# Kernel optimization log

Measured on AMD Instinct MI355X. Metric: run time of the kernel, lower is better.

## Reference

```python
"""Hybrid autoregressive decoder trunk (DEPTH layers), all mixing causal.

Per layer:
  x += 0.5 * SwiGLU_1(RMSNorm(x))                                   macaron first half-step
  h  = RMSNorm(x); [q/k/v all groups | gates] = h @ w_in              single combined input projection
  A  = dilated sliding-window attention, 3 head groups (128,1),(512,4),(2048,16),
       partial rotary, group outputs merged by softmax-denominator weights
  B  = stick-breaking attention (no softmax, no positional encoding, strictly causal)
  x += w_out( sigmoid(g_A) * (A @ w_proj_dil) + sigmoid(g_B) * (B @ w_proj_sb) )
  x += 0.5 * SwiGLU_2(RMSNorm(x))                                   macaron second half-step
final RMSNorm.

Input  x: (BATCH, SEQ, D_MODEL) float32; per-layer parameters stacked on a leading DEPTH axis.
Output  : (BATCH, SEQ, D_MODEL).
"""
import jax, jax.numpy as jnp
from jax import lax

D_MODEL = 1024
BATCH = 4
SEQ = 4096
DEPTH = 2

HEAD_DIM = 64
N_HEADS_TOTAL = D_MODEL // HEAD_DIM
N_SB_HEADS = N_HEADS_TOTAL // 4
DIL_GROUPS = ((128, 1), (512, 4), (2048, 16))
N_DIL_GROUPS = len(DIL_GROUPS)
HEADS_PER_GROUP = (N_HEADS_TOTAL - N_SB_HEADS) // N_DIL_GROUPS
N_DIL_HEADS = HEADS_PER_GROUP * N_DIL_GROUPS
D_DIL = N_DIL_HEADS * HEAD_DIM
D_DIL_OUT = HEADS_PER_GROUP * HEAD_DIM
D_SB = N_SB_HEADS * HEAD_DIM
D_IN = 3 * D_DIL + 3 * D_SB + 2 * D_MODEL
D_FF = 128 * ((8 * D_MODEL // 3 + 127) // 128)
ROPE_THETA = 500000.0
ROPE_DIM = HEAD_DIM // 4
Q_BLOCK = 128
RMS_EPS = 1e-6


def rms_norm(x, gain):
    xf = x.astype(jnp.float32)
    xf = xf * lax.rsqrt(jnp.mean(xf * xf, axis=-1, keepdims=True) + RMS_EPS)
    return (xf * gain.astype(jnp.float32)).astype(x.dtype)


def swiglu(x, w_gate, w_up, w_down):
    return (jax.nn.silu(x @ w_gate) * (x @ w_up)) @ w_down


def rope_tables(seq_len):
    pos = jnp.arange(seq_len, dtype=jnp.float32)
    inv_freq = ROPE_THETA ** (-jnp.arange(0, ROPE_DIM, 2, dtype=jnp.float32) / ROPE_DIM)
    ang = pos[:, None] * inv_freq[None, :]
    return jnp.cos(ang), jnp.sin(ang)


def apply_partial_rope(x, cos, sin):
    half = ROPE_DIM // 2
    x1 = x[..., :half]
    x2 = x[..., half:ROPE_DIM]
    c = cos.astype(x.dtype)
    s = sin.astype(x.dtype)
    return jnp.concatenate([x1 * c - x2 * s, x2 * c + x1 * s, x[..., ROPE_DIM:]], axis=-1)


def dilated_window_attention(q, k, v, window, dilation):
    """Causal dilated sliding window: query t reads t, t-d, t-2d, ..., t-window.
    Keys are gathered by stride: positions with equal residue mod d form a sub-sequence,
    inside which the pattern is a banded causal window of span = window/d steps.
    q,k,v: (B, H, T, dh). Returns output (B, H, T, dh) float32 and log-denominator (B, H, T)."""
    B, H, T, dh = q.shape
    span = window // dilation
    unit = span * dilation
    t_pad = -(-T // unit) * unit
    n_sub = t_pad // dilation
    n_blk = n_sub // span

    def to_blocks(a):
        a = jnp.pad(a, ((0, 0), (0, 0), (0, t_pad - T), (0, 0)))
        a = a.reshape(B, H, n_sub, dilation, dh).transpose(0, 1, 3, 2, 4)
        return a.reshape(B, H, dilation, n_blk, span, dh)

    qb, kb, vb = to_blocks(q), to_blocks(k), to_blocks(v)

    def with_prev(a):
        prev = jnp.pad(a, ((0, 0), (0, 0), (0, 0), (1, 0), (0, 0), (0, 0)))[:, :, :, :-1]
        return jnp.concatenate([prev, a], axis=4)

    kw, vw = with_prev(kb), with_prev(vb)
    s = jnp.einsum('bhrnqd,bhrnkd->bhrnqk', qb, kw).astype(jnp.float32) * (dh ** -0.5)
    qi = jnp.arange(span)[:, None]
    kj = jnp.arange(2 * span)[None, :]
    dist = qi + span - kj
    band = (dist >= 0) & (dist <= span)
    blk = jnp.arange(n_blk)[:, None, None]
    valid = band[None] & ((blk > 0) | (kj >= span)[None])
    s = jnp.where(valid, s, -jnp.inf)
    m = jnp.max(s, axis=-1, keepdims=True)
    p = jnp.exp(s - m)
    denom = jnp.sum(p, axis=-1, keepdims=True)
    o = jnp.einsum('bhrnqk,bhrnkd->bhrnqd', p, vw.astype(jnp.float32)) / denom
    lse = (m + jnp.log(denom))[..., 0]
    o = o.reshape(B, H, dilation, n_sub, dh).transpose(0, 1, 3, 2, 4).reshape(B, H, t_pad, dh)[:, :, :T]
    lse = lse.reshape(B, H, dilation, n_sub).transpose(0, 1, 3, 2).reshape(B, H, t_pad)[:, :, :T]
    return o, lse


def stick_breaking_attention(q, k, v):
    """o_t = sum_{s<t} beta[t,s] prod_{s<j<t} (1 - beta[t,j]) v_s, beta = sigmoid(q.k/sqrt(d)).
    q,k,v: (B, H, T, dh); swept over 128-query blocks. Returns (B, H, T, dh)."""
    B, H, T, dh = q.shape
    n_blk = T // Q_BLOCK
    qb = q.reshape(B, H, n_blk, Q_BLOCK, dh).transpose(2, 0, 1, 3, 4)
    kpos = jnp.arange(T)
    vf = v.astype(jnp.float32)

    def block(args):
        q_blk, b = args
        z = jnp.einsum('bhqd,bhkd->bhqk', q_blk, k).astype(jnp.float32) * (dh ** -0.5)
        qpos = b * Q_BLOCK + jnp.arange(Q_BLOCK)
        past = kpos[None, :] < qpos[:, None]
        log_beta = jax.nn.log_sigmoid(z)
        log_keep = jnp.where(past, jax.nn.log_sigmoid(-z), 0.0)
        after = lax.cumsum(log_keep, axis=3, reverse=True) - log_keep
        w = jnp.where(past, jnp.exp(log_beta + after), 0.0)
        return jnp.einsum('bhqk,bhkd->bhqd', w, vf)

    o = lax.map(block, (qb, jnp.arange(n_blk)))
    return o.transpose(1, 2, 0, 3, 4).reshape(B, H, T, dh).astype(q.dtype)


def hybrid_mixer(h, w_in, w_proj_dil, w_proj_sb, w_out, cos, sin):
    B, T, _ = h.shape
    proj = h @ w_in
    o1 = 3 * D_DIL
    o2 = o1 + 3 * D_SB
    o3 = o2 + D_MODEL
    qkv_d = proj[..., :o1].reshape(B, T, 3, N_DIL_HEADS, HEAD_DIM).transpose(2, 0, 3, 1, 4)
    q_d = apply_partial_rope(qkv_d[0], cos, sin)
    k_d = apply_partial_rope(qkv_d[1], cos, sin)
    v_d = qkv_d[2]
    outs, lses = [], []
    for g, (window, dilation) in enumerate(DIL_GROUPS):
        hs = slice(g * HEADS_PER_GROUP, (g + 1) * HEADS_PER_GROUP)
        o, lse = dilated_window_attention(q_d[:, hs], k_d[:, hs], v_d[:, hs], window, dilation)
        outs.append(o)
        lses.append(lse)
    w_grp = jax.nn.softmax(jnp.stack(lses, axis=0), axis=0)
    o_dil = jnp.sum(w_grp[..., None] * jnp.stack(outs, axis=0), axis=0).astype(h.dtype)
    o_dil = o_dil.transpose(0, 2, 1, 3).reshape(B, T, D_DIL_OUT)
    qkv_s = proj[..., o1:o2].reshape(B, T, 3, N_SB_HEADS, HEAD_DIM).transpose(2, 0, 3, 1, 4)
    o_sb = stick_breaking_attention(qkv_s[0], qkv_s[1], qkv_s[2])
    o_sb = o_sb.transpose(0, 2, 1, 3).reshape(B, T, D_SB)
    gate_dil = jax.nn.sigmoid(proj[..., o2:o3])
    gate_sb = jax.nn.sigmoid(proj[..., o3:])
    y = gate_dil * (o_dil @ w_proj_dil) + gate_sb * (o_sb @ w_proj_sb)
    return y @ w_out


def setup_inputs(seed: int = 0) -> dict:
    key = jax.random.key(seed)
    ks = jax.random.split(key, 16)
    f32 = jnp.float32

    def dense(k, shape, fan_in):
        return jax.random.normal(k, shape, f32) * (fan_in ** -0.5)

    def gain(k, shape):
        return 1.0 + 0.05 * jax.random.normal(k, shape, f32)

    return {
        "x": jax.random.normal(ks[0], (BATCH, SEQ, D_MODEL), f32),
        "norm_ffn1": gain(ks[1], (DEPTH, D_MODEL)),
        "ffn1_w_gate": dense(ks[2], (DEPTH, D_MODEL, D_FF), D_MODEL),
        "ffn1_w_up": dense(ks[3], (DEPTH, D_MODEL, D_FF), D_MODEL),
        "ffn1_w_down": dense(ks[4], (DEPTH, D_FF, D_MODEL), D_FF),
        "norm_mix": gain(ks[5], (DEPTH, D_MODEL)),
        "w_in": dense(ks[6], (DEPTH, D_MODEL, D_IN), D_MODEL),
        "w_proj_dil": dense(ks[7], (DEPTH, D_DIL_OUT, D_MODEL), D_DIL_OUT),
        "w_proj_sb": dense(ks[8], (DEPTH, D_SB, D_MODEL), D_SB),
        "w_out": dense(ks[9], (DEPTH, D_MODEL, D_MODEL), D_MODEL),
        "norm_ffn2": gain(ks[10], (DEPTH, D_MODEL)),
        "ffn2_w_gate": dense(ks[11], (DEPTH, D_MODEL, D_FF), D_MODEL),
        "ffn2_w_up": dense(ks[12], (DEPTH, D_MODEL, D_FF), D_MODEL),
        "ffn2_w_down": dense(ks[13], (DEPTH, D_FF, D_MODEL), D_FF),
        "norm_final": gain(ks[14], (D_MODEL,)),
    }


def reference(x, norm_ffn1, ffn1_w_gate, ffn1_w_up, ffn1_w_down, norm_mix, w_in,
              w_proj_dil, w_proj_sb, w_out, norm_ffn2, ffn2_w_gate, ffn2_w_up,
              ffn2_w_down, norm_final):
    T = x.shape[1]
    cos, sin = rope_tables(T)
    for l in range(DEPTH):
        x = x + 0.5 * swiglu(rms_norm(x, norm_ffn1[l]), ffn1_w_gate[l], ffn1_w_up[l], ffn1_w_down[l])
        x = x + hybrid_mixer(rms_norm(x, norm_mix[l]), w_in[l], w_proj_dil[l], w_proj_sb[l],
                             w_out[l], cos, sin)
        x = x + 0.5 * swiglu(rms_norm(x, norm_ffn2[l]), ffn2_w_gate[l], ffn2_w_up[l], ffn2_w_down[l])
    return rms_norm(x, norm_final)
```

## Files before the change

### kernel.hip

```cpp
#include <hip/hip_runtime.h>
#include <hip/hip_cooperative_groups.h>
#include <cstdio>
#include <cstdint>
namespace cg = cooperative_groups;
namespace pg8 {
#define PG8_LAS __attribute__((address_space(3)))
typedef unsigned short bf16_t;
typedef short bf16x8 __attribute__((ext_vector_type(8)));
typedef float f32x4 __attribute__((ext_vector_type(4)));
typedef unsigned u32x4 __attribute__((ext_vector_type(4)));
constexpr int BM = 256, BK = 64, HALF = 128, HTB = HALF * BK * 2  , STAGE_BYTES = 8 * HTB, NXCD = 8, WGM = 8;

__host__ __device__ __forceinline__ int lds_byte(int r, int c) { const int st = (r >> 4) * 2 + (c >> 5), rr = r & 15, cc = c & 31, ob = rr * 64 + cc * 2; return st * 1024 + (ob ^ (((ob >> 9) & 1) << 5)); }
__host__ __device__ __forceinline__ void stage_rc(int b, int& R, int& C) { const int st = b / 1024, sb = b % 1024, swz = sb ^ (((sb >> 9) & 1) << 5); R = (st >> 1) * 16 + swz / 64; C = (st & 1) * 32 + (swz % 64) / 2; }
__host__ __device__ __forceinline__ int perm32(int rho) { const int n = rho >> 4, i = rho & 15; return 8 * (i >> 2) + 4 * n + (i & 3); }

struct Unit { int pm, pn, ui, sel; };
struct Gemm { const bf16_t* A; const bf16_t* Bt; int M, N, K; const bf16_t* A2 = nullptr; const bf16_t* Bt2 = nullptr; };

struct StaticOrder {
    int nM, nN, nwg, G, c;
    __host__ __device__ void init(int M, int N, int G_, int c_) { nM = M / BM; nN = N / BM; nwg = nM * nN; G = G_; c = c_; }
    __host__ __device__ bool next(int i, Unit& u) const {
        const long L = (long)i * G + c; if (L >= nwg) return false;
        int wgid = (int)L; { const int q = nwg / NXCD, r = nwg % NXCD, xcd = wgid % NXCD, off = wgid / NXCD; wgid = (xcd < r ? xcd * (q + 1) : r * (q + 1) + (xcd - r) * q) + off; }
        const int nig = WGM * nN, gid = wgid / nig, fm = gid * WGM, gsz = (nM - fm) < WGM ? (nM - fm) : WGM;
        u.pm = fm + ((wgid % nig) % gsz); u.pn = (wgid % nig) / gsz; u.ui = i; u.sel = 0; return true;
    }
    __device__ __forceinline__ void a_ready(const Unit&) const {}
    __device__ __forceinline__ void done(const Unit&) const {}
};
struct PairOrder : StaticOrder {
    __host__ __device__ bool next(int i, Unit& u) const { if (i >= 2) return false; if (!StaticOrder::next(0, u)) return false; u.ui = i; u.sel = i; return true; }
};

typedef float f32x2_cv __attribute__((ext_vector_type(2))); typedef __bf16 bf16x2_cv __attribute__((ext_vector_type(2)));
__device__ __forceinline__ unsigned cvt_pk_bf16(float lo, float hi) { const f32x2_cv v = {lo, hi}; const bf16x2_cv b = __builtin_convertvector(v, bf16x2_cv); return __builtin_bit_cast(unsigned, b); }
typedef unsigned u32x2 __attribute__((ext_vector_type(2)));
constexpr float LOG2E = 1.4426950408889634f;
constexpr int RSL_UNITS = 8;
__device__ __forceinline__ float row_rstd(const float* ssqp, int r) {
    const f32x4* p = (const f32x4*)(ssqp + (size_t)r * 16);
    const f32x4 a = p[0], b = p[1], c = p[2], d = p[3];
    const float s = (((a[0] + a[1]) + (a[2] + a[3])) + ((b[0] + b[1]) + (b[2] + b[3]))) + (((c[0] + c[1]) + (c[2] + c[3])) + ((d[0] + d[1]) + (d[2] + d[3])));
    return __builtin_amdgcn_rsqf(s * (1.0f / 1024.0f) + 1e-6f);
}
__device__ __forceinline__ float bf2f(unsigned short b) { return __uint_as_float(((unsigned)b) << 16); }
struct EpiSwiglu {
    static constexpr bool PERM = true, AFTER_DRAIN = false, HAS_INIT = false;
    bf16_t* H; const float* ssqp; const PG8_LAS float* rsl;
    __device__ __forceinline__ void operator()(const f32x4 (&acc)[2][2][4][2], const Unit& u, int wr, int wc, int fr, int fq) const {
        const int row0 = u.pm * BM + wr * 64 + fr, col0 = u.pn * 128 + wc * 32 + 8 * fq;
#pragma unroll
        for (int ai = 0; ai < 2; ++ai)
#pragma unroll
            for (int m = 0; m < 4; ++m) {
                const int r = row0 + ai * HALF + m * 16; const float rs = rsl[u.ui * 256 + ai * HALF + wr * 64 + m * 16 + fr];
                const float nrl = -rs * LOG2E, rs2 = rs * rs; f32x4 hq[2];
#pragma unroll
                for (int n = 0; n < 2; ++n) { const f32x4 ga = acc[ai][0][m][n], ua = acc[ai][1][m][n]; const f32x4 x = ga * nrl; f32x4 e;
                    e[0] = __builtin_amdgcn_exp2f(x[0]); e[1] = __builtin_amdgcn_exp2f(x[1]); e[2] = __builtin_amdgcn_exp2f(x[2]); e[3] = __builtin_amdgcn_exp2f(x[3]);
                    const f32x4 d = e + 1.0f; f32x4 rc; rc[0] = __builtin_amdgcn_rcpf(d[0]); rc[1] = __builtin_amdgcn_rcpf(d[1]); rc[2] = __builtin_amdgcn_rcpf(d[2]); rc[3] = __builtin_amdgcn_rcpf(d[3]);
                    hq[n] = (ga * ua) * (rc * rs2); }
                u32x4 w; w.x = cvt_pk_bf16(hq[0][0], hq[0][1]); w.y = cvt_pk_bf16(hq[0][2], hq[0][3]); w.z = cvt_pk_bf16(hq[1][0], hq[1][1]); w.w = cvt_pk_bf16(hq[1][2], hq[1][3]);
                *(u32x4*)(H + ((unsigned)r * 2816u + (unsigned)col0)) = w;
            }
    }
};
template <bool BASE32> struct EpiResid {
    static constexpr bool PERM = true, AFTER_DRAIN = false, HAS_INIT = true;
    const float* base32; bf16_t* xb; float* ssqp; float alpha;
    __device__ __forceinline__ void init(f32x4 (&acc)[2][2][4][2], const Unit& u, int wr, int wc, int fr, int fq) const {
        const unsigned row0 = u.pm * BM + wr * 64 + fr, col0 = u.pn * BM + wc * 32 + 8 * fq; const float ia = 1.0f / alpha;
#pragma unroll
        for (int ai = 0; ai < 2; ++ai)
#pragma unroll
            for (int m = 0; m < 4; ++m)
#pragma unroll
                for (int bj = 0; bj < 2; ++bj) { const unsigned off = (row0 + ai * HALF + m * 16) * 1024u + col0 + bj * HALF;
                    f32x4 b0, b1;
                    if (BASE32) { b0 = *(const f32x4*)(base32 + off); b1 = *(const f32x4*)(base32 + off + 4); }
                    else { const u32x4 bw = *(const u32x4*)(xb + off);
                        b0[0] = __uint_as_float(bw.x << 16); b0[1] = __uint_as_float(bw.x & 0xffff0000u); b0[2] = __uint_as_float(bw.y << 16); b0[3] = __uint_as_float(bw.y & 0xffff0000u);
                        b1[0] = __uint_as_float(bw.z << 16); b1[1] = __uint_as_float(bw.z & 0xffff0000u); b1[2] = __uint_as_float(bw.w << 16); b1[3] = __uint_as_float(bw.w & 0xffff0000u); }
                    acc[ai][bj][m][0] = b0 * ia; acc[ai][bj][m][1] = b1 * ia; }
    }
// ... 101 lines not shown
                        dst = GATE + ((unsigned)r * 2048u + (unsigned)((pn - 12) * 256 + colt));
                    } else {
                        if (dorope) {
                            const f32x4* cs = (const f32x4*)(rope + ((unsigned)t * 16u + 8u * (unsigned)fq));
                            const f32x4 c01 = cs[0], c23 = cs[1];
                            { const float x1 = v[0], x2 = v[1]; v[0] = x1 * c01[0] - x2 * c01[1]; v[1] = x2 * c01[0] + x1 * c01[1]; }
                            { const float x1 = v[2], x2 = v[3]; v[2] = x1 * c01[2] - x2 * c01[3]; v[3] = x2 * c01[2] + x1 * c01[3]; }
                            { const float x1 = v[4], x2 = v[5]; v[4] = x1 * c23[0] - x2 * c23[1]; v[5] = x2 * c23[0] + x1 * c23[1]; }
                            { const float x1 = v[6], x2 = v[7]; v[6] = x1 * c23[2] - x2 * c23[3]; v[7] = x2 * c23[2] + x1 * c23[3]; }
                        }
#pragma unroll
                        for (int i = 0; i < 8; ++i) v[i] *= qs;
                        { const unsigned cc = (unsigned)(pn * 256 + colt); dst = QKV + (((cc >> 6) * 16384u + (unsigned)r) * 64u + (cc & 63u)); }
                    }
                    u32x4 w; w.x = cvt_pk_bf16(v[0], v[1]); w.y = cvt_pk_bf16(v[2], v[3]); w.z = cvt_pk_bf16(v[4], v[5]); w.w = cvt_pk_bf16(v[6], v[7]);
                    *(u32x4*)dst = w;
                }
                asm volatile("" ::: "memory");
            }
    }
};
template <bool SECOND> struct EpiGate {
    static constexpr bool PERM = true, AFTER_DRAIN = false, HAS_INIT = false;
    const bf16_t* gate; bf16_t* Y1; bf16_t* Y;
    __device__ __forceinline__ void operator()(const f32x4 (&acc)[2][2][4][2], const Unit& u, int wr, int wc, int fr, int fq) const {
        const unsigned row0 = u.pm * BM + wr * 64 + fr, col0 = u.pn * BM + wc * 32 + 8 * fq;
#pragma unroll
        for (int ai = 0; ai < 2; ++ai)
#pragma unroll
            for (int m = 0; m < 4; ++m) {
                const unsigned r = row0 + ai * HALF + m * 16;
#pragma unroll
                for (int bj = 0; bj < 2; ++bj) {
                    const unsigned c = col0 + bj * HALF; const unsigned go = r * 2048u + c, yo = r * 1024u + c;
                    const u32x4 gw = *(const u32x4*)(gate + go);
                    f32x4 a0 = acc[ai][bj][m][0], a1 = acc[ai][bj][m][1];
                    a0[0] *= __uint_as_float(gw.x << 16); a0[1] *= __uint_as_float(gw.x & 0xffff0000u); a0[2] *= __uint_as_float(gw.y << 16); a0[3] *= __uint_as_float(gw.y & 0xffff0000u);
                    a1[0] *= __uint_as_float(gw.z << 16); a1[1] *= __uint_as_float(gw.z & 0xffff0000u); a1[2] *= __uint_as_float(gw.w << 16); a1[3] *= __uint_as_float(gw.w & 0xffff0000u);
                    if (!SECOND) { u32x4 w; w.x = cvt_pk_bf16(a0[0], a0[1]); w.y = cvt_pk_bf16(a0[2], a0[3]); w.z = cvt_pk_bf16(a1[0], a1[1]); w.w = cvt_pk_bf16(a1[2], a1[3]); *(u32x4*)(Y1 + yo) = w; }
                    else { const u32x4 yw = *(const u32x4*)(Y1 + yo);
                        a0[0] += __uint_as_float(yw.x << 16); a0[1] += __uint_as_float(yw.x & 0xffff0000u); a0[2] += __uint_as_float(yw.y << 16); a0[3] += __uint_as_float(yw.y & 0xffff0000u);
                        a1[0] += __uint_as_float(yw.z << 16); a1[1] += __uint_as_float(yw.z & 0xffff0000u); a1[2] += __uint_as_float(yw.w << 16); a1[3] += __uint_as_float(yw.w & 0xffff0000u);
                        u32x4 w; w.x = cvt_pk_bf16(a0[0], a0[1]); w.y = cvt_pk_bf16(a0[2], a0[3]); w.z = cvt_pk_bf16(a1[0], a1[1]); w.w = cvt_pk_bf16(a1[2], a1[3]);
                        __builtin_amdgcn_raw_buffer_store_b128(w, __builtin_amdgcn_make_buffer_rsrc(Y, 0, 16384 * 1024 * 2, 0x00020000), yo * 2u, 0,   16); }
                    asm volatile("" ::: "memory");
                }
            }
    }
};
struct EpiGate2 {
    static constexpr bool PERM = true, AFTER_DRAIN = false, HAS_INIT = false;
    const bf16_t* gate; bf16_t* Y1; bf16_t* Y;
    __device__ __forceinline__ void operator()(const f32x4 (&acc)[2][2][4][2], const Unit& u, int wr, int wc, int fr, int fq) const {
        const unsigned row0 = u.pm * BM + wr * 64 + fr, col0 = u.pn * BM + wc * 32 + 8 * fq; const bool second = u.sel != 0; const unsigned gofs = second ? 1024u : 0u;
#pragma unroll
        for (int ai = 0; ai < 2; ++ai)
#pragma unroll
            for (int m = 0; m < 4; ++m) {
                const unsigned r = row0 + ai * HALF + m * 16;
#pragma unroll
                for (int bj = 0; bj < 2; ++bj) {
                    const unsigned c = col0 + bj * HALF; const unsigned go = r * 2048u + gofs + c, yo = r * 1024u + c;
                    const u32x4 gw = *(const u32x4*)(gate + go);
                    f32x4 a0 = acc[ai][bj][m][0], a1 = acc[ai][bj][m][1];
                    a0[0] *= __uint_as_float(gw.x << 16); a0[1] *= __uint_as_float(gw.x & 0xffff0000u); a0[2] *= __uint_as_float(gw.y << 16); a0[3] *= __uint_as_float(gw.y & 0xffff0000u);
                    a1[0] *= __uint_as_float(gw.z << 16); a1[1] *= __uint_as_float(gw.z & 0xffff0000u); a1[2] *= __uint_as_float(gw.w << 16); a1[3] *= __uint_as_float(gw.w & 0xffff0000u);
                    if (second) { const u32x4 yw = *(const u32x4*)(Y1 + yo);
                        a0[0] += __uint_as_float(yw.x << 16); a0[1] += __uint_as_float(yw.x & 0xffff0000u); a0[2] += __uint_as_float(yw.y << 16); a0[3] += __uint_as_float(yw.y & 0xffff0000u);
                        a1[0] += __uint_as_float(yw.z << 16); a1[1] += __uint_as_float(yw.z & 0xffff0000u); a1[2] += __uint_as_float(yw.w << 16); a1[3] += __uint_as_float(yw.w & 0xffff0000u); }
                    u32x4 w; w.x = cvt_pk_bf16(a0[0], a0[1]); w.y = cvt_pk_bf16(a0[2], a0[3]); w.z = cvt_pk_bf16(a1[0], a1[1]); w.w = cvt_pk_bf16(a1[2], a1[3]);
                    if (second) __builtin_amdgcn_raw_buffer_store_b128(w, __builtin_amdgcn_make_buffer_rsrc(Y, 0, 16384 * 1024 * 2, 0x00020000), yo * 2u, 0,   16);
                    else *(u32x4*)(Y1 + yo) = w;
                    asm volatile("" ::: "memory");
                }
            }
    }
};

template <class Epi, class Sched, bool ALIGN_EPI = false, bool SP2 = false>
__device__ __forceinline__ void gemm_phase(PG8_LAS unsigned char* lds, const Gemm g, const Sched& S, const Epi& E) {
    int tid_ = threadIdx.x; asm volatile("" : "+v"(tid_));
    const int tid = tid_, wid = __builtin_amdgcn_readfirstlane(tid >> 6), lane = tid & 63, wr = wid >> 2, wc = wid & 3, fr = lane & 15, fq = lane >> 4;
    const int K = g.K, nt = K / BK;
    unsigned voffA[2], voffB[2];
#pragma unroll
    for (int i = 0; i < 2; ++i) { int R, C; stage_rc(tid * 16 + i * 8192, R, C); const int Rb = Epi::PERM ? ((R & ~31) + perm32(R & 31)) : R;
        voffA[i] = (unsigned)(R * K + C) * 2u; voffB[i] = (unsigned)(Rb * K + C) * 2u; }
    const size_t kstep = (size_t)(BK * 2);
    const size_t hstep = (size_t)HALF * K * 2;
    const size_t tstep = 2 * hstep;
    const unsigned ldsw = (unsigned)wid * 1024u;
    const int aoff = lds_byte(wr * 64 + fr, fq * 8), boff = lds_byte(wc * 32 + fr, fq * 8);
#define PG8_SA(b, h) (((b) * 2 + (h)) * HTB)
#define PG8_SB(b, h) ((4 + (b) * 2 + (h)) * HTB)
#define PG8_STAGE(bufoff, gbase, voff) do { _Pragma("unroll") for (int _i = 0; _i < 2; ++_i) \
        __builtin_amdgcn_global_load_lds((const unsigned*)((const char*)(gbase) + (voff)[_i]), (PG8_LAS unsigned*)(lds + (bufoff) + ldsw + _i * 8192), 16, 0, 0); } while (0)
#define PG8_LDA(dst, b, h) do { _Pragma("unroll") for (int m = 0; m < 4; ++m) _Pragma("unroll") for (int k = 0; k < 2; ++k) dst[m][k] = *(const PG8_LAS bf16x8*)(lds + PG8_SA(b, h) + aoff + m * 2048 + k * 1024); } while (0)
#define PG8_LDB(dst, b, h) do { _Pragma("unroll") for (int n = 0; n < 2; ++n) _Pragma("unroll") for (int k = 0; k < 2; ++k) dst[n][k] = *(const PG8_LAS bf16x8*)(lds + PG8_SB(b, h) + boff + n * 2048 + k * 1024); } while (0)
#define PG8_MMA(ai, bj, At, Bt) do { __builtin_amdgcn_s_setprio(1); _Pragma("unroll") for (int m = 0; m < 4; ++m) _Pragma("unroll") for (int n = 0; n < 2; ++n) _Pragma("unroll") for (int k = 0; k < 2; ++k) \
        acc[ai][bj][m][n] = __builtin_amdgcn_mfma_f32_16x16x32_bf16(Bt[n][k], At[m][k], acc[ai][bj][m][n], 0, 0, 0); __builtin_amdgcn_s_setprio(0); } while (0)
#define PG8_WAIT_V(n) asm volatile("s_waitcnt vmcnt(" #n ")" ::: "memory")
#define PG8_WAIT_L(n) asm volatile("s_waitcnt lgkmcnt(" #n ")" ::: "memory")
#define PG8_BAR __builtin_amdgcn_s_barrier()
#define PG8_SCHED __builtin_amdgcn_sched_barrier(0)
    Unit cur, nxt; int ui = 0;
    if (!S.next(0, cur)) return;
    f32x4 acc[2][2][4][2];
// ... 159 lines not shown
    unsigned* bar; unsigned x;
    volatile LAS unsigned* st;
};

__device__ __forceinline__ XcdBarrier xcd_barrier_post(unsigned* bar, volatile LAS unsigned* st) {
    XcdBarrier b; b.bar = bar; b.x = xb_xcc_id(); b.st = st;
    if (threadIdx.x == 0) (void)xb_add(&bar[XB_XCNT(b.x)], 1u);
    return b;
}
__device__ __forceinline__ void xcd_barrier_complete(unsigned* bar, unsigned x, unsigned& nloc, unsigned& nx) {
    const unsigned G = gridDim.x * gridDim.y * gridDim.z;
    unsigned sum, cnt, mine, sp = 0u;
    for (;;) {
        sum = 0u; cnt = 0u; mine = 0u;
#pragma unroll
        for (unsigned j = 0; j < 16; ++j) { const unsigned c = xb_ld(&bar[XB_XCNT(j)]); sum += c; cnt += (c > 0u) ? 1u : 0u; mine = (j == x) ? c : mine; }
        if (sum == G) break;
        __builtin_amdgcn_s_sleep(1);
        if ((++sp & 255u) == 0u) { if (xb_ld(&bar[XB_TMO])) break; if (sp > XB_SPIN_CAP) { atomicAdd(&bar[XB_TMO], 1u); break; } }
    }
    nloc = mine > 0u ? mine : 1u; nx = cnt > 0u ? cnt : 1u;
}

__device__ __forceinline__ void xcd_barrier(const XcdBarrier& b) {
    asm volatile("s_waitcnt vmcnt(0)" ::: "memory");
    __syncthreads();
    if (threadIdx.x == 0) {
        unsigned* bar = b.bar;
        __builtin_amdgcn_s_waitcnt(0);
        unsigned nloc = b.st[0], nx = b.st[1];
        if (nloc == 0u) { xcd_barrier_complete(bar, b.x, nloc, nx); b.st[0] = nloc; b.st[1] = nx; }
        const unsigned old = xb_add(&bar[XB_XSUB(b.x)], 1u);
        const unsigned gen = old / nloc;
        if (old + 1u == (gen + 1u) * nloc) {
            __builtin_amdgcn_fence(__ATOMIC_RELEASE, "agent");
            asm volatile("s_waitcnt vmcnt(0)" ::: "memory");
            const unsigned og = xb_add(&bar[XB_TOP], 1u);
            const unsigned tg = og / nx;
            if (og + 1u == (tg + 1u) * nx) xb_add(&bar[XB_TOPGEN], 1u);
            else XB_SPIN(xb_ld(&bar[XB_TOPGEN]) == tg, bar);
            __builtin_amdgcn_fence(__ATOMIC_ACQUIRE, "agent");
            xb_add(&bar[XB_XGEN(b.x)], 1u);
            asm volatile("s_waitcnt vmcnt(0)" ::: "memory");
        } else {
            XB_SPIN(xb_ld(&bar[XB_XGEN(b.x)]) == gen, bar);
            __builtin_amdgcn_fence(__ATOMIC_ACQUIRE, "agent");
            asm volatile("s_waitcnt vmcnt(0)" ::: "memory");
        }
    }
    __syncthreads();
}


template <class Sched> __device__ __forceinline__ void fill_rstd_table(const Sched& S, const float* ssqp, LAS unsigned char* lds, int tid) {
    LAS float* rsl_w = (LAS float*)(lds + RSL_OFF); const int half = tid >> 8, row = tid & 255;
    f32x4 pv[4][4]; bool ok[4];
#pragma unroll
    for (int k = 0; k < 4; ++k) { pg8::Unit uu; ok[k] = S.next(2 * k + half, uu);
        if (ok[k]) { const f32x4* p = (const f32x4*)(ssqp + (size_t)(uu.pm * 256 + row) * 16); pv[k][0] = p[0]; pv[k][1] = p[1]; pv[k][2] = p[2]; pv[k][3] = p[3]; } }
#pragma unroll
    for (int k = 0; k < 4; ++k) if (ok[k]) { const f32x4 t = (pv[k][0] + pv[k][1]) + (pv[k][2] + pv[k][3]);
        rsl_w[(2 * k + half) * 256 + row] = __builtin_amdgcn_rsqf(((t[0] + t[1]) + (t[2] + t[3])) * (1.0f / 1024.0f) + 1e-6f); }
    __syncthreads();
}
constexpr int CI_D1 = 2816, CI_IN = 4224, CI_B = 6784, CI_D2 = 9600, CI_PD = 11008, CI_PS = 11136, CI_OUT = 11264, CI_END = 11776;
struct ConvItem { const float* wp; const float* gp; bf16* dp; int ldw, K; bool rperm; };
struct ConvSrc { const float *n1, *wg1, *wu1, *wd1, *nm, *win, *wpd, *wps, *wout, *n2, *wg2, *wu2, *wd2; };
__device__ __forceinline__ ConvItem conv_decode(const ConvSrc& S, int l, int r, unsigned char* dA, unsigned char* dB, int lane) {
    const float* src; const float* gain = nullptr; bf16* dst; int ldw = D, K = D, kb, nb, sc0; bool rperm = false;
    if (r < CI_D1) { kb = r / 176; nb = r % 176; const int pn = nb >> 3, i8 = nb & 7; src = (i8 < 4 ? S.wg1 : S.wu1) + (size_t)l * D * FF; gain = S.n1 + (size_t)l * D; dst = (bf16*)(dA + W_1CAT); ldw = FF; sc0 = 128 * pn + 32 * (i8 & 3); }
    else if (r < CI_IN) { r -= CI_D1; kb = r / 32; nb = r % 32; src = S.wd1 + (size_t)l * FF * D; dst = (bf16*)(dA + W_D1); K = FF; sc0 = 32 * nb; }
    else if (r < CI_B) { r -= CI_IN; kb = r / 160; nb = r % 160; src = S.win + (size_t)l * D * NIN; gain = S.nm + (size_t)l * D; dst = (bf16*)(dA + W_IN); ldw = NIN; sc0 = 32 * nb; rperm = (nb < 48) && !(nb & 1); }
    else if (r < CI_D2) { r -= CI_B; kb = r / 176; nb = r % 176; const int pn = nb >> 3, i8 = nb & 7; src = (i8 < 4 ? S.wg2 : S.wu2) + (size_t)l * D * FF; gain = S.n2 + (size_t)l * D; dst = (bf16*)(dB + W_2CAT); ldw = FF; sc0 = 128 * pn + 32 * (i8 & 3); }
    else if (r < CI_PD) { r -= CI_D2; kb = r / 32; nb = r % 32; src = S.wd2 + (size_t)l * FF * D; dst = (bf16*)(dB + W_D2); K = FF; sc0 = 32 * nb; }
    else if (r < CI_PS) { r -= CI_PD; kb = r / 32; nb = r % 32; src = S.wpd + (size_t)l * 256 * D; dst = (bf16*)(dB + W_PD); K = 256; sc0 = 32 * nb; }
    else if (r < CI_OUT) { r -= CI_PS; kb = r / 32; nb = r % 32; src = S.wps + (size_t)l * 256 * D; dst = (bf16*)(dB + W_PS); K = 256; sc0 = 32 * nb; }
    else { r -= CI_OUT; kb = r / 32; nb = r % 32; src = S.wout + (size_t)l * D * D; dst = (bf16*)(dB + W_OUT); sc0 = 32 * nb; }
    const int c4 = lane & 7, kr = lane >> 3, k0 = 64 * kb;
    ConvItem I; I.wp = src + (size_t)(k0 + kr) * ldw + sc0 + 4 * c4; I.gp = gain ? gain + k0 + kr : nullptr; I.dp = dst + (size_t)(32 * nb) * K + k0; I.ldw = ldw; I.K = K; I.rperm = rperm;
    return I;
}
__device__ __forceinline__ void conv_load(f32x4 (&v)[8], const ConvItem& I) {
#pragma unroll
    for (int i = 0; i < 8; ++i) v[i] = *(const f32x4*)(I.wp + (size_t)(8 * i) * I.ldw);
}
__device__ __forceinline__ void conv_finish(f32x4 (&v)[8], const ConvItem& I, LAS float* scr, int lane) {
    const int c4 = lane & 7, kr = lane >> 3;
    if (I.gp) {
#pragma unroll
        for (int i = 0; i < 8; ++i) v[i] *= I.gp[8 * i];
    }
    int p[4];
#pragma unroll
    for (int e = 0; e < 4; ++e) { const int sc = 4 * c4 + e; p[e] = (I.rperm && sc < 16) ? (sc < 8 ? 2 * sc : 2 * (sc - 8) + 1) : sc; }
#pragma unroll
    for (int i = 0; i < 8; ++i)
#pragma unroll
        for (int e = 0; e < 4; ++e) scr[(kr + 8 * i) * 33 + p[e]] = v[i][e];
    LDS_WAIT();
    const int c = lane & 7;
#pragma unroll
    for (int jj = 0; jj < 4; ++jj) { const int n = (lane >> 3) + 8 * jj; const LAS float* s = scr + (8 * c) * 33 + n;
        u32x4 o; o.x = pk2(s[0 * 33], s[1 * 33]); o.y = pk2(s[2 * 33], s[3 * 33]); o.z = pk2(s[4 * 33], s[5 * 33]); o.w = pk2(s[6 * 33], s[7 * 33]);
        *(u32x4*)(I.dp + (size_t)n * I.K + 8 * c) = o; }
    LDS_WAIT();
}
__device__ __forceinline__ void conv_items(const ConvSrc& S, int l, int lo, int hi, unsigned char* dA, unsigned char* dB, LAS unsigned char* lds, int widx, int nw, int wave, int lane) {
    LAS float* scr = (LAS float*)(lds + wave * 8704);
    int it = lo + widx; if (it >= hi) return;
    ConvItem cur = conv_decode(S, l, __builtin_amdgcn_readfirstlane(it), dA, dB, lane); f32x4 v[8]; conv_load(v, cur);
    for (;;) {
        const int itn = it + nw; const bool more = itn < hi;
        ConvItem nxt = cur; f32x4 vn[8];
        if (more) { nxt = conv_decode(S, l, __builtin_amdgcn_readfirstlane(itn), dA, dB, lane); conv_load(vn, nxt); }
        conv_finish(v, cur, scr, lane);
        if (!more) break;
        cur = nxt; it = itn;
// ... 237 lines not shown
__device__ __forceinline__ void attn_phase(unsigned char* Pws, unsigned char* Pscr, LAS unsigned char* lds, int G, int wg, int NGW, int wave, int lane) {
    LAS unsigned char* vb = lds + wave * 4096;
    const bf16* QKV = (const bf16*)(Pws + WS_R);
    const int v = (G % 8 == 0) ? (wg % 8) * (G / 8) + wg / 8 : wg;
    const int base = v * NWAVES + wave;
    for (int it = base; it < 2048; it += NGW) { const int itu = __builtin_amdgcn_readfirstlane(it);
#if SB_EARLY_EXIT
        sb_item(QKV, (bf16*)(Pws + WS_OS), vb, itu >> 7, itu & 127, lane);
#else
        sb_item(QKV, (bf16*)(Pws + WS_OS), vb, itu >> 7, ((itu & 127) + 16 * (itu >> 8)) & 127, lane);
#endif
    }
    dil_items(QKV, (bf16*)(Pscr + OUT_OD3), (float*)(Pws + WS_LSE), vb, base, NGW, lane);
}
__device__ __forceinline__ void merge_phase(unsigned char* Pws, unsigned char* Pscr, int idx_lo, int idx_hi, int first, int stride) {
    const bf16* OD3 = (const bf16*)(Pscr + OUT_OD3); bf16* OD = (bf16*)(Pscr + OUT_OD); const float* LSE = (const float*)(Pws + WS_LSE);
    const __amdgpu_buffer_rsrc_t odr = __builtin_amdgcn_make_buffer_rsrc(OD, 0, M * 256 * 2, 0x00020000);
    for (int idx = idx_lo + first; idx < idx_hi; idx += stride) {
        const int t = idx >> 5, hh = (idx >> 3) & 3, ch = idx & 7;
        const float l0 = LSE[(size_t)t * 12 + hh], l1 = LSE[(size_t)t * 12 + 4 + hh], l2 = LSE[(size_t)t * 12 + 8 + hh];
        const float mx = fmaxf(l0, fmaxf(l1, l2)); float e0 = __expf(l0 - mx), e1 = __expf(l1 - mx), e2 = __expf(l2 - mx); const float inv = 1.0f / (e0 + e1 + e2);
        e0 *= inv; e1 *= inv; e2 *= inv;
        const u32x4 a = *(const u32x4*)(OD3 + (size_t)t * 768 + hh * 64 + ch * 8), bq = *(const u32x4*)(OD3 + (size_t)t * 768 + (4 + hh) * 64 + ch * 8), cq = *(const u32x4*)(OD3 + (size_t)t * 768 + (8 + hh) * 64 + ch * 8);
        u32x4 o;
#pragma unroll
        for (int k = 0; k < 4; ++k) {
            const float lo = e0 * __uint_as_float(a[k] << 16) + e1 * __uint_as_float(bq[k] << 16) + e2 * __uint_as_float(cq[k] << 16);
            const float hi = e0 * __uint_as_float(a[k] & 0xffff0000u) + e1 * __uint_as_float(bq[k] & 0xffff0000u) + e2 * __uint_as_float(cq[k] & 0xffff0000u);
            o[k] = pk2(lo, hi);
        }
        __builtin_amdgcn_raw_buffer_store_b128(o, odr, (unsigned)(t * 256 + hh * 64 + ch * 8) * 2u, 0,   16);
    }
}
__device__ __forceinline__ void merge_quarter(unsigned char* Pws, unsigned char* Pscr, int idx_lo, int tid) {
    const bf16* OD3 = (const bf16*)(Pscr + OUT_OD3); bf16* OD = (bf16*)(Pscr + OUT_OD); const float* LSE = (const float*)(Pws + WS_LSE);
    const __amdgpu_buffer_rsrc_t odr = __builtin_amdgcn_make_buffer_rsrc(OD, 0, M * 256 * 2, 0x00020000);
    float ls[4][3]; u32x4 v[4][3];
#pragma unroll
    for (int j = 0; j < 4; ++j) { const unsigned idx = (unsigned)(idx_lo + tid + 512 * j), t = idx >> 5, hh = (idx >> 3) & 3, ch = idx & 7;
#pragma unroll
        for (int g = 0; g < 3; ++g) { ls[j][g] = LSE[t * 12u + 4u * g + hh]; v[j][g] = *(const u32x4*)(OD3 + (t * 768u + (4u * g + hh) * 64u + ch * 8u)); } }
#pragma unroll
    for (int j = 0; j < 4; ++j) { const unsigned idx = (unsigned)(idx_lo + tid + 512 * j), t = idx >> 5, hh = (idx >> 3) & 3, ch = idx & 7;
        const float mx = fmaxf(ls[j][0], fmaxf(ls[j][1], ls[j][2])); float e0 = __expf(ls[j][0] - mx), e1 = __expf(ls[j][1] - mx), e2 = __expf(ls[j][2] - mx); const float inv = 1.0f / (e0 + e1 + e2);
        e0 *= inv; e1 *= inv; e2 *= inv;
        u32x4 o;
#pragma unroll
        for (int k = 0; k < 4; ++k) {
            const float lo = e0 * __uint_as_float(v[j][0][k] << 16) + e1 * __uint_as_float(v[j][1][k] << 16) + e2 * __uint_as_float(v[j][2][k] << 16);
            const float hi = e0 * __uint_as_float(v[j][0][k] & 0xffff0000u) + e1 * __uint_as_float(v[j][1][k] & 0xffff0000u) + e2 * __uint_as_float(v[j][2][k] & 0xffff0000u);
            o[k] = pk2(lo, hi);
        }
        __builtin_amdgcn_raw_buffer_store_b128(o, odr, (t * 256u + hh * 64u + ch * 8u) * 2u, 0,   16); }
}
__device__ __forceinline__ void panel_sync(unsigned* cnt, int pm, int wave, int lane) {
    asm volatile("s_waitcnt vmcnt(0)" ::: "memory");
    __syncthreads();
    if (wave == 0) {
        if (lane == 0) __hip_atomic_fetch_add(cnt + 64 * pm, 1u, __ATOMIC_RELAXED, __HIP_MEMORY_SCOPE_AGENT);
        unsigned spins = 0;
        while ((unsigned)__builtin_amdgcn_readfirstlane(__hip_atomic_load(cnt + 64 * pm, __ATOMIC_RELAXED, __HIP_MEMORY_SCOPE_AGENT)) < 4u) { __builtin_amdgcn_s_sleep(1); if (++spins > (1u << 20)) break; }
        __builtin_amdgcn_fence(__ATOMIC_ACQUIRE, "agent"); }
    asm volatile("s_waitcnt vmcnt(0) lgkmcnt(0)" ::: "memory"); __syncthreads();
}
__device__ __forceinline__ void final_phase(unsigned char* Pws, float* Pout, const float* Pnf, int gw, int NGW, int lane) {
    const float* ssqp = (const float*)(Pws + WS_SSQ); const f32x4* gf = (const f32x4*)Pnf + 2 * lane; const bf16* xb = (const bf16*)(Pws + WS_XB);
    for (int m = gw; m < M; m += NGW) {
        const float rs = pg8::row_rstd(ssqp, m);
        const u32x4* xr = (const u32x4*)(xb + (size_t)m * D) + lane; f32x4* orow = (f32x4*)(Pout + (size_t)m * D) + 2 * lane;
#pragma unroll
        for (int j = 0; j < 2; ++j) { const u32x4 w = xr[64 * j];
            const f32x4 v0 = {__uint_as_float(w.x << 16), __uint_as_float(w.x & 0xffff0000u), __uint_as_float(w.y << 16), __uint_as_float(w.y & 0xffff0000u)};
            const f32x4 v1 = {__uint_as_float(w.z << 16), __uint_as_float(w.z & 0xffff0000u), __uint_as_float(w.w << 16), __uint_as_float(w.w & 0xffff0000u)};
            orow[128 * j] = v0 * rs * gf[128 * j]; orow[128 * j + 1] = v1 * rs * gf[128 * j + 1]; }
    }
}

struct Args { const float* in[15]; float* out; unsigned char* ws; int ph_lo, ph_hi; };
constexpr int N_PHASES = 10 * DEPTH + 1;
__global__ void __launch_bounds__(NWAVES * 64, 2) fwd_megakernel(Args args) {
    extern __shared__ __attribute__((aligned(16))) unsigned char lds_raw[];
    LAS unsigned char* lds = (LAS unsigned char*)lds_raw;
    cg::grid_group grid = cg::this_grid();
    volatile LAS unsigned* bst = (volatile LAS unsigned*)(lds + 131072);
    if (threadIdx.x < 2) bst[threadIdx.x] = 0u;
    __syncthreads();
    (void)xcd_barrier_post((unsigned*)(args.ws + WS_BAR), bst);
    for (int ph = args.ph_lo; ph < args.ph_hi; ++ph) {
        const __attribute__((address_space(4))) unsigned char* ka = (const __attribute__((address_space(4))) unsigned char*)__builtin_amdgcn_kernarg_segment_ptr();
        asm volatile("" : "+s"(ka));
#define KARG(i) (*(const float* const __attribute__((address_space(4)))*)(ka + 8 * (i)))
        const float* Px = KARG(0); float* Pout = (float*)KARG(15); unsigned char* ws = (unsigned char*)KARG(16);
        int tid = threadIdx.x, G = gridDim.x, wg = blockIdx.x; asm volatile("" : "+v"(tid), "+s"(G), "+s"(wg));
        const int lane = tid & 63, wave = __builtin_amdgcn_readfirstlane(tid >> 6);
        const int gw = wave * G + wg, NGW = G * NWAVES;
        const int gtid = wg * (NWAVES * 64) + tid, NT = G * NWAVES * 64;
        unsigned char* wsw = ws + WS_W;
        float* ssqp = (float*)(ws + WS_SSQ);
        bf16* XB = (bf16*)(ws + WS_XB); bf16* H = (bf16*)(ws + WS_R); bf16* QKV = (bf16*)(ws + WS_R); bf16* GATE = (bf16*)(ws + WS_GATE);
        const int l = ph / 10, k = (ph == N_PHASES - 1) ? 10 : ph % 10;
        const bool fuse_final = (G == 256);
        if (k == 10 && fuse_final) continue;
        const bool chain = (G == 256);
        if ((k == 6 || k == 7) && chain) continue;
        if (k == 0 && l > 0) continue;
        unsigned char* dA1 = (unsigned char*)Pout + 32 * MiB;
        unsigned char* wA = (l == 0) ? wsw : dA1;
        if (k == 0) {
            { const ConvSrc CS{KARG(1), KARG(2), KARG(3), KARG(4), KARG(5), KARG(6), KARG(7), KARG(8), KARG(9), KARG(10), KARG(11), KARG(12), KARG(13)}; conv_phase(Px, CS, ws, l, lds, gw, NGW, wave, lane); }
        }
        else if (k == 1 || k == 8) {
            pg8::Gemm g{XB, (const bf16*)(k == 1 ? wA + W_1CAT : wsw + W_2CAT), M, 2 * FF, D}; pg8::StaticOrder S; S.init(M, 2 * FF, G, wg);
            fill_rstd_table(S, ssqp, lds, tid);
            pg8::EpiSwiglu E{H, ssqp, (const LAS float*)(lds + RSL_OFF)};
            pg8::gemm_phase<pg8::EpiSwiglu, pg8::StaticOrder, true, true>(lds, g, S, E);
            if ((l == 0) || (k == 1)) {
                const int rem = ((M / 256) * (2 * FF / 256)) % G; const bool idle = (rem == 0) || (wg >= rem);
                if (idle) {
                    const int nidle = (rem == 0) ? G : G - rem, iw = (rem == 0) ? wg : wg - rem;
                    const ConvSrc CS{KARG(1), KARG(2), KARG(3), KARG(4), KARG(5), KARG(6), KARG(7), KARG(8), KARG(9), KARG(10), KARG(11), KARG(12), KARG(13)};
                    const int lo = (l == 0) ? (k == 1 ? 0 : CI_IN) : CI_B, hi = (l == 0) ? (k == 1 ? CI_IN : CI_B) : CI_END;
                    conv_items(CS, 1, lo, hi, dA1, wsw, lds, wave * nidle + iw, nidle * NWAVES, wave, lane);
                }
            }
        } else if (k == 2 || k == 9) {
            pg8::Gemm g{H, (const bf16*)(k == 2 ? wA + W_D1 : wsw + W_D2), M, D, FF}; pg8::StaticOrder S; S.init(M, D, G, wg);
            if (ph == 2) { pg8::EpiResid<true> E{Px, XB, ssqp, 0.5f}; pg8::gemm_phase<pg8::EpiResid<true>, pg8::StaticOrder, true, true>(lds, g, S, E); }
            else if (ph == N_PHASES - 2 && fuse_final) { pg8::EpiResidFinal E{XB, Pout, KARG(14), (unsigned*)(ws + WS_XSLOT), (unsigned*)(ws + WS_CNT), 0.5f};
                pg8::gemm_phase<pg8::EpiResidFinal, pg8::StaticOrder, true, true>(lds, g, S, E); }
            else { pg8::EpiResid<false> E{nullptr, XB, ssqp, 0.5f}; pg8::gemm_phase<pg8::EpiResid<false>, pg8::StaticOrder, true, true>(lds, g, S, E); }
        } else if (k == 3) {
            pg8::Gemm g{XB, (const bf16*)(wA + W_IN), M, NIN, D}; pg8::StaticOrder S; S.init(M, NIN, G, wg);
            fill_rstd_table(S, ssqp, lds, tid);
            pg8::EpiWin E{QKV, GATE, ssqp, (const float*)(ws + WS_ROPE), (const LAS float*)(lds + RSL_OFF)};
            pg8::gemm_phase<pg8::EpiWin, pg8::StaticOrder, true, true>(lds, g, S, E);
        } else if (k == 4) {
            attn_phase(ws, (unsigned char*)Pout, lds, G, wg, NGW, wave, lane);
        }
        else if (k == 5) {
            pg8::Unit pu; { pg8::StaticOrder S; S.init(M, D, G, wg); S.next(0, pu); }
            unsigned* pcnt = (unsigned*)(ws + WS_PCNT) + (size_t)l * 2 * 4096;
            if (chain) { const int r0 = pu.pm * 256 + pu.pn * 64; merge_quarter(ws, (unsigned char*)Pout, r0 * 32, tid); panel_sync(pcnt, pu.pm, wave, lane); }
            else merge_phase(ws, (unsigned char*)Pout, 0, M * 32, gtid, NT);
            if (chain) {
                int K256 = 256; asm volatile("" : "+s"(K256));
                { pg8::Gemm g{(const bf16*)((unsigned char*)Pout + OUT_OD), (const bf16*)(wsw + W_PD), M, D, K256, (const bf16*)(ws + WS_OS), (const bf16*)(wsw + W_PS)}; pg8::PairOrder S; S.init(M, D, G, wg);
                  pg8::EpiGate2 E{GATE, (bf16*)(ws + WS_Y1), (bf16*)(ws + WS_Y)};
                  pg8::gemm_phase<pg8::EpiGate2, pg8::PairOrder, true, true>(lds, g, S, E); }
                panel_sync(pcnt + 4096, pu.pm, wave, lane);
                { pg8::Gemm g{(const bf16*)(ws + WS_Y), (const bf16*)(wsw + W_OUT), M, D, D}; pg8::StaticOrder S; S.init(M, D, G, wg);
                  pg8::EpiResid<false> E{nullptr, XB, ssqp, 1.0f};
                  pg8::gemm_phase<pg8::EpiResid<false>, pg8::StaticOrder, true, true>(lds, g, S, E); }
            }
        }
        else if (k == 6) {
            int K256 = 256; asm volatile("" : "+s"(K256));
            { pg8::Gemm g{(const bf16*)((unsigned char*)Pout + OUT_OD), (const bf16*)(wsw + W_PD), M, D, K256}; pg8::StaticOrder S; S.init(M, D, G, wg);
              pg8::EpiGate<false> E{GATE, (bf16*)(ws + WS_Y1), (bf16*)(ws + WS_Y)};
              pg8::gemm_phase<pg8::EpiGate<false>, pg8::StaticOrder, true, true>(lds, g, S, E); }
            { pg8::Gemm g{(const bf16*)(ws + WS_OS), (const bf16*)(wsw + W_PS), M, D, K256}; pg8::StaticOrder S; S.init(M, D, G, wg);
              pg8::EpiGate<true> E{GATE + 1024, (bf16*)(ws + WS_Y1), (bf16*)(ws + WS_Y)};
              pg8::gemm_phase<pg8::EpiGate<true>, pg8::StaticOrder, true, true>(lds, g, S, E); }
        } else if (k == 7) {
            pg8::Gemm g{(const bf16*)(ws + WS_Y), (const bf16*)(wsw + W_OUT), M, D, D}; pg8::StaticOrder S; S.init(M, D, G, wg);
            pg8::EpiResid<false> E{nullptr, XB, ssqp, 1.0f};
            pg8::gemm_phase<pg8::EpiResid<false>, pg8::StaticOrder, true, true>(lds, g, S, E);
        } else final_phase(ws, Pout, KARG(14), gw, NGW, lane);
        if (ph + 1 < args.ph_hi && !(fuse_final && ph == N_PHASES - 2)) {
            unsigned* barw = (unsigned*)(ws + WS_BAR);
            if (args.ph_hi > 1000) grid.sync();
            { XcdBarrier bar; bar.bar = barw; bar.x = xb_xcc_id(); bar.st = bst; xcd_barrier(bar);
            }
        }
    }
}

extern "C" void kernel_launch(void* const* d_in, const int* in_sizes, int n_in, void* d_out, int out_size, void* d_ws, size_t ws_size, hipStream_t stream) {
    static int grid = 0;
    if (grid == 0) {
        if (n_in != 15 || in_sizes[0] != M * D || out_size != M * D || ws_size < WS_END) { fprintf(stderr, "kernel_launch: unexpected shapes (n_in %d, in0 %d, out %d, ws %zu)\n", n_in, n_in > 0 ? in_sizes[0] : -1, out_size, ws_size); grid = -1; return; }
        int dev = 0, cus = 0, per_cu = 0;
        if (hipGetDevice(&dev) != hipSuccess || hipDeviceGetAttribute(&cus, hipDeviceAttributeMultiprocessorCount, dev) != hipSuccess) { grid = -1; return; }
        if (hipFuncSetAttribute((const void*)fwd_megakernel, hipFuncAttributeMaxDynamicSharedMemorySize, LDS_BYTES) != hipSuccess) { fprintf(stderr, "kernel_launch: hipFuncSetAttribute failed\n"); grid = -1; return; }
        if (hipOccupancyMaxActiveBlocksPerMultiprocessor(&per_cu, (const void*)fwd_megakernel, NWAVES * 64, LDS_BYTES) != hipSuccess || per_cu < 1) { fprintf(stderr, "kernel_launch: occupancy query says %d\n", per_cu); per_cu = 1; }
        (void)hipGetLastError();
        grid = cus;
        if (grid < 176) { fprintf(stderr, "kernel_launch: %d CUs: the per-workgroup rstd table holds 8 units per GEMM phase (needs >= 176 workgroups)\n", grid); grid = -1; return; }
    }
    if (grid < 0) return;
    Args a{};
    for (int i = 0; i < 15; ++i) a.in[i] = (const float*)d_in[i];
    a.out = (float*)d_out; a.ws = (unsigned char*)d_ws;
#if N_LAUNCH_MODE == 0
    a.ph_lo = 0; a.ph_hi = N_PHASES;
    if (hipMemsetAsync((char*)d_ws + WS_BAR, 0, WS_ZERO_BYTES, stream) != hipSuccess) { fprintf(stderr, "kernel_launch: memset of the barrier words failed\n"); return; }
    void* kargs[] = {&a};
    const hipError_t e = hipLaunchCooperativeKernel((const void*)fwd_megakernel, dim3(grid), dim3(NWAVES * 64), kargs, LDS_BYTES, stream);
    if (e != hipSuccess) fprintf(stderr, "kernel_launch: cooperative launch failed: %s (grid %d)\n", hipGetErrorString(e), grid);
#else
// ... 7 lines not shown
```

Measured before the change: 1.769 ms.

## Defer merge panel barrier until second projection GEMM in chained mixer

The merge step now only signals arrival on the panel counter instead of waiting for all four quarter-merges. The paired projection GEMM is reordered to run the stick-breaking operand first, since it does not depend on the merge, and it waits on the counter only before the dilated-attention unit that does. Gate offsets are swapped to match the new order. The shared rstd-table helper is also replaced by an inline single-pass loop over up to eight units using 256 threads. The intent is to overlap merge completion with useful GEMM work, at the cost of a spin-wait inside the GEMM schedule.

```diff
diff --git a/kernel.hip b/kernel.hip
--- a/kernel.hip
+++ b/kernel.hip
@@ -31,7 +31,17 @@
     __device__ __forceinline__ void done(const Unit&) const {}
 };
 struct PairOrder : StaticOrder {
+    unsigned* cnt;
     __host__ __device__ bool next(int i, Unit& u) const { if (i >= 2) return false; if (!StaticOrder::next(0, u)) return false; u.ui = i; u.sel = i; return true; }
+    __device__ __forceinline__ void a_ready(const Unit& u) const {
+        if (u.sel == 1 && cnt != nullptr) {
+            if (threadIdx.x < 64) { unsigned spins = 0;
+                while ((unsigned)__builtin_amdgcn_readfirstlane(__hip_atomic_load(cnt + 64 * u.pm, __ATOMIC_RELAXED, __HIP_MEMORY_SCOPE_AGENT)) < 4u) { __builtin_amdgcn_s_sleep(1); if (++spins > (1u << 20)) break; }
+                __builtin_amdgcn_fence(__ATOMIC_ACQUIRE, "agent");
+                asm volatile("s_waitcnt vmcnt(0)" ::: "memory"); }
+            asm volatile("" ::: "memory"); __builtin_amdgcn_s_barrier(); asm volatile("" ::: "memory");
+        }
+    }
 };
 
 typedef float f32x2_cv __attribute__((ext_vector_type(2))); typedef __bf16 bf16x2_cv __attribute__((ext_vector_type(2)));
@@ -239,7 +249,7 @@
     static constexpr bool PERM = true, AFTER_DRAIN = false, HAS_INIT = false;
     const bf16_t* gate; bf16_t* Y1; bf16_t* Y;
     __device__ __forceinline__ void operator()(const f32x4 (&acc)[2][2][4][2], const Unit& u, int wr, int wc, int fr, int fq) const {
-        const unsigned row0 = u.pm * BM + wr * 64 + fr, col0 = u.pn * BM + wc * 32 + 8 * fq; const bool second = u.sel != 0; const unsigned gofs = second ? 1024u : 0u;
+        const unsigned row0 = u.pm * BM + wr * 64 + fr, col0 = u.pn * BM + wc * 32 + 8 * fq; const bool second = u.sel != 0; const unsigned gofs = second ? 0u : 1024u;
 #pragma unroll
         for (int ai = 0; ai < 2; ++ai)
 #pragma unroll
@@ -505,17 +515,6 @@
 }
 
 
-template <class Sched> __device__ __forceinline__ void fill_rstd_table(const Sched& S, const float* ssqp, LAS unsigned char* lds, int tid) {
-    LAS float* rsl_w = (LAS float*)(lds + RSL_OFF); const int half = tid >> 8, row = tid & 255;
-    f32x4 pv[4][4]; bool ok[4];
-#pragma unroll
-    for (int k = 0; k < 4; ++k) { pg8::Unit uu; ok[k] = S.next(2 * k + half, uu);
-        if (ok[k]) { const f32x4* p = (const f32x4*)(ssqp + (size_t)(uu.pm * 256 + row) * 16); pv[k][0] = p[0]; pv[k][1] = p[1]; pv[k][2] = p[2]; pv[k][3] = p[3]; } }
-#pragma unroll
-    for (int k = 0; k < 4; ++k) if (ok[k]) { const f32x4 t = (pv[k][0] + pv[k][1]) + (pv[k][2] + pv[k][3]);
-        rsl_w[(2 * k + half) * 256 + row] = __builtin_amdgcn_rsqf(((t[0] + t[1]) + (t[2] + t[3])) * (1.0f / 1024.0f) + 1e-6f); }
-    __syncthreads();
-}
 constexpr int CI_D1 = 2816, CI_IN = 4224, CI_B = 6784, CI_D2 = 9600, CI_PD = 11008, CI_PS = 11136, CI_OUT = 11264, CI_END = 11776;
 struct ConvItem { const float* wp; const float* gp; bf16* dp; int ldw, K; bool rperm; };
 struct ConvSrc { const float *n1, *wg1, *wu1, *wd1, *nm, *win, *wpd, *wps, *wout, *n2, *wg2, *wu2, *wd2; };
@@ -859,6 +858,11 @@
             o[k] = pk2(lo, hi);
         }
         __builtin_amdgcn_raw_buffer_store_b128(o, odr, (t * 256u + hh * 64u + ch * 8u) * 2u, 0,   16); }
+}
+__device__ __forceinline__ void panel_arrive(unsigned* cnt, int pm, int wave, int lane) {
+    asm volatile("s_waitcnt vmcnt(0)" ::: "memory");
+    __syncthreads();
+    if (wave == 0 && lane == 0) __hip_atomic_fetch_add(cnt + 64 * pm, 1u, __ATOMIC_RELAXED, __HIP_MEMORY_SCOPE_AGENT);
 }
 __device__ __forceinline__ void panel_sync(unsigned* cnt, int pm, int wave, int lane) {
     asm volatile("s_waitcnt vmcnt(0)" ::: "memory");
@@ -918,7 +922,10 @@
         }
         else if (k == 1 || k == 8) {
             pg8::Gemm g{XB, (const bf16*)(k == 1 ? wA + W_1CAT : wsw + W_2CAT), M, 2 * FF, D}; pg8::StaticOrder S; S.init(M, 2 * FF, G, wg);
-            fill_rstd_table(S, ssqp, lds, tid);
+            { const LAS float* rsl_c = (const LAS float*)(lds + RSL_OFF); LAS float* rsl_w = (LAS float*)(lds + RSL_OFF); pg8::Unit uu;
+#pragma unroll 1
+              for (int i = 0; i < pg8::RSL_UNITS; ++i) if (S.next(i, uu) && tid < 256) rsl_w[i * 256 + tid] = pg8::row_rstd(ssqp, uu.pm * 256 + tid);
+              __syncthreads(); (void)rsl_c; }
             pg8::EpiSwiglu E{H, ssqp, (const LAS float*)(lds + RSL_OFF)};
             pg8::gemm_phase<pg8::EpiSwiglu, pg8::StaticOrder, true, true>(lds, g, S, E);
             if ((l == 0) || (k == 1)) {
@@ -938,7 +945,10 @@
             else { pg8::EpiResid<false> E{nullptr, XB, ssqp, 0.5f}; pg8::gemm_phase<pg8::EpiResid<false>, pg8::StaticOrder, true, true>(lds, g, S, E); }
         } else if (k == 3) {
             pg8::Gemm g{XB, (const bf16*)(wA + W_IN), M, NIN, D}; pg8::StaticOrder S; S.init(M, NIN, G, wg);
-            fill_rstd_table(S, ssqp, lds, tid);
+            { const LAS float* rsl_c = (const LAS float*)(lds + RSL_OFF); LAS float* rsl_w = (LAS float*)(lds + RSL_OFF); pg8::Unit uu;
+#pragma unroll 1
+              for (int i = 0; i < pg8::RSL_UNITS; ++i) if (S.next(i, uu) && tid < 256) rsl_w[i * 256 + tid] = pg8::row_rstd(ssqp, uu.pm * 256 + tid);
+              __syncthreads(); (void)rsl_c; }
             pg8::EpiWin E{QKV, GATE, ssqp, (const float*)(ws + WS_ROPE), (const LAS float*)(lds + RSL_OFF)};
             pg8::gemm_phase<pg8::EpiWin, pg8::StaticOrder, true, true>(lds, g, S, E);
         } else if (k == 4) {
@@ -947,11 +957,11 @@
         else if (k == 5) {
             pg8::Unit pu; { pg8::StaticOrder S; S.init(M, D, G, wg); S.next(0, pu); }
             unsigned* pcnt = (unsigned*)(ws + WS_PCNT) + (size_t)l * 2 * 4096;
-            if (chain) { const int r0 = pu.pm * 256 + pu.pn * 64; merge_quarter(ws, (unsigned char*)Pout, r0 * 32, tid); panel_sync(pcnt, pu.pm, wave, lane); }
+            if (chain) { const int r0 = pu.pm * 256 + pu.pn * 64; merge_quarter(ws, (unsigned char*)Pout, r0 * 32, tid); panel_arrive(pcnt, pu.pm, wave, lane); }
             else merge_phase(ws, (unsigned char*)Pout, 0, M * 32, gtid, NT);
             if (chain) {
                 int K256 = 256; asm volatile("" : "+s"(K256));
-                { pg8::Gemm g{(const bf16*)((unsigned char*)Pout + OUT_OD), (const bf16*)(wsw + W_PD), M, D, K256, (const bf16*)(ws + WS_OS), (const bf16*)(wsw + W_PS)}; pg8::PairOrder S; S.init(M, D, G, wg);
+                { pg8::Gemm g{(const bf16*)(ws + WS_OS), (const bf16*)(wsw + W_PS), M, D, K256, (const bf16*)((unsigned char*)Pout + OUT_OD), (const bf16*)(wsw + W_PD)}; pg8::PairOrder S; S.init(M, D, G, wg); S.cnt = pcnt;
                   pg8::EpiGate2 E{GATE, (bf16*)(ws + WS_Y1), (bf16*)(ws + WS_Y)};
                   pg8::gemm_phase<pg8::EpiGate2, pg8::PairOrder, true, true>(lds, g, S, E); }
                 panel_sync(pcnt + 4096, pu.pm, wave, lane);
```

Result: no change. 1.753 ms (median of 2 runs) (-0.9%).
